# Kernel optimization log

Measured on AMD Instinct MI355X. Metric: run time of the kernel, lower is better.

Reference implementation:

```python
"""Hybrid diffusion / flow-matching backbone over latent tokens: 4 interleaved layers (S5, HGRN2, S5, HGRN2).

Each layer has one token mixer and then a squared-ReLU MLP. Every sub-layer uses sandwich RMSNorm and adaLN
(shift/scale/gate from SiLU(cond)). The context is an un-noised prefix that shares all layer weights. Context
tokens are modulated by c_ctx and read only context; latent tokens are modulated by c and read context + latent.
In the recurrent mixers each latent scan starts from the same-direction final context state.

Inputs : x (BATCH, SEQ, D_MODEL), c (BATCH, D_MODEL), ctx (BATCH, CTX_LEN, D_MODEL), c_ctx (D_MODEL,), weights.
Output : latent stream (BATCH, SEQ, D_MODEL).
"""
import math, functools
import jax, jax.numpy as jnp
from jax import lax

D_MODEL = 2048
BATCH = 1
SEQ = 8192
DEPTH = 4

GRID_W = 64
CTX_LEN = 256
N_MIXERS = 2
S5_GROUP = 16
S5_GROUPS = D_MODEL // S5_GROUP
S5_STATE = 64
S5_DT_MIN = 0.001
S5_DT_MAX = 0.1
HG_HEADS = 16
HG_DK = D_MODEL // HG_HEADS
HG_DV = D_MODEL // HG_HEADS
HG_CHUNK = 32
MLP_HIDDEN = 4 * D_MODEL
NORM_EPS = 1e-6


def rmsnorm(x, g):
    xf = x.astype(jnp.float32)
    y = xf * lax.rsqrt(jnp.mean(xf * xf, axis=-1, keepdims=True) + NORM_EPS)
    return (y * g.astype(jnp.float32)).astype(x.dtype)


def adaln(cond, w, b):
    return jnp.split(jax.nn.silu(cond) @ w + b, 6, axis=-1)


def modulate(h, shift, scale):
    return h * (1 + scale) + shift


def raster_to_colmajor(h):
    b, n, d = h.shape
    rows = n // GRID_W
    return h.reshape(b, rows, GRID_W, d).transpose(0, 2, 1, 3).reshape(b, n, d)


def colmajor_to_raster(h):
    b, n, d = h.shape
    rows = n // GRID_W
    return h.reshape(b, GRID_W, rows, d).transpose(0, 2, 1, 3).reshape(b, n, d)


def sq_relu_mlp(h, w1, w2):
    return jnp.square(jax.nn.relu(h @ w1)) @ w2


def s5_discretise(a_re, a_im, log_dt, b_re, b_im):
    lam = lax.complex(a_re.astype(jnp.float32), a_im.astype(jnp.float32))
    dt = jnp.exp(log_dt.astype(jnp.float32))[:, None]
    lam_bar = jnp.exp(lam * dt)
    b = lax.complex(b_re.astype(jnp.float32), b_im.astype(jnp.float32))
    b_bar = ((lam_bar - 1) / lam)[..., None] * b
    return lam_bar, b_bar


def _lin_rec_combine(e1, e2):
    a1, b1 = e1
    a2, b2 = e2
    return a1 * a2, a2 * b1 + b2


def s5_scan(u, lam_bar, b_bar, s0, reverse):
    bu = jnp.einsum('btgh,gph->btgp', u, b_bar)
    first = -1 if reverse else 0
    bu = bu.at[:, first].add(lam_bar * s0)
    a = jnp.broadcast_to(lam_bar, bu.shape)
    _, states = lax.associative_scan(_lin_rec_combine, (a, bu), axis=1, reverse=reverse)
    return states


def s5_mixer(h_ctx, h_lat, a_re, a_im, log_dt, b_re, b_im, c_re, c_im, d_skip, w_glu, ctx_out):
    def to_groups(h):
        return h.astype(jnp.float32).reshape(h.shape[0], h.shape[1], S5_GROUPS, S5_GROUP)

    u_ctx, u_lat = to_groups(h_ctx), to_groups(h_lat)
    uc_ctx, uc_lat = u_ctx.astype(jnp.complex64), u_lat.astype(jnp.complex64)
    d = d_skip.astype(jnp.float32).reshape(S5_GROUPS, S5_GROUP)
    y_lat = u_lat * d
    y_ctx = u_ctx * d if ctx_out else None
    s0 = jnp.zeros((h_lat.shape[0], S5_GROUPS, S5_STATE), jnp.complex64)
    for direction in range(2):
        reverse = direction == 1
        lam_bar, b_bar = s5_discretise(a_re[direction], a_im[direction], log_dt[direction],
                                       b_re[direction], b_im[direction])
        c_mat = lax.complex(c_re[direction].astype(jnp.float32), c_im[direction].astype(jnp.float32))
        st_ctx = s5_scan(uc_ctx, lam_bar, b_bar, s0, reverse)
        s_ctx_final = st_ctx[:, 0] if reverse else st_ctx[:, -1]
        st_lat = s5_scan(uc_lat, lam_bar, b_bar, s_ctx_final, reverse)
        y_lat = y_lat + jnp.einsum('btgp,ghp->btgh', st_lat, c_mat).real
        if ctx_out:
            y_ctx = y_ctx + jnp.einsum('btgp,ghp->btgh', st_ctx, c_mat).real

    def glu_out(y, h):
        z = jax.nn.gelu(y.reshape(h.shape).astype(h.dtype))
        a, g = jnp.split(z @ w_glu, 2, axis=-1)
        return a * jax.nn.sigmoid(g)

    return (glu_out(y_ctx, h_ctx) if ctx_out else None), glu_out(y_lat, h_lat)


def hgrn_project(h, w_in, with_query):
    def heads(t):
        return t.astype(jnp.float32).reshape(t.shape[0], t.shape[1], HG_HEADS, -1)
    if with_query:
        q, i, zf, zb, g = jnp.split(h @ w_in, 5, axis=-1)
        return heads(jax.nn.silu(q)), heads(i), heads(zf), heads(zb), g
    i, zf, zb = jnp.split(h @ w_in[:, D_MODEL:4 * D_MODEL], 3, axis=-1)
    return None, heads(i), heads(zf), heads(zb), None


def forget_gate(logit, lb):
    lb = lb.astype(jnp.float32).reshape(HG_HEADS, HG_DK)
    log_f = jnp.logaddexp(jax.nn.log_sigmoid(logit), jnp.log(lb) + jax.nn.log_sigmoid(-logit))
    k = (1 - lb) * jax.nn.sigmoid(-logit)
    return log_f, k


def chunked_gated_recurrence(q, k, v, logf, s0):
    b_, t, h, kd = k.shape
    n = t // HG_CHUNK

    def chunks(z):
        return z.reshape(b_, n, HG_CHUNK, h, z.shape[-1])

    k, v, logf = chunks(k), chunks(v), chunks(logf)
    cum = jnp.cumsum(logf, axis=2)
    cum_last = cum[:, :, -1]
    k_end = k * jnp.exp(cum_last[:, :, None] - cum)
    u = jnp.einsum('bnchk,bnchv->bnhkv', k_end, v)

    def step(s, inp):
        decay, inc = inp
        return decay[..., None] * s + inc, s

    s_fin, s_in = lax.scan(step, s0, (jnp.moveaxis(jnp.exp(cum_last), 1, 0), jnp.moveaxis(u, 1, 0)))
    if q is None:
        return None, s_fin
    s_in = jnp.moveaxis(s_in, 0, 1)
    q = chunks(q)
    qb = q * jnp.exp(cum)
    kb = k * jnp.exp(-cum)
    scores = jnp.einsum('bnchk,bnshk->bnhcs', qb, kb)
    mask = jnp.tril(jnp.ones((HG_CHUNK, HG_CHUNK), dtype=bool))
    scores = jnp.where(mask, scores, 0.0)
    o = jnp.einsum('bnhcs,bnshv->bnchv', scores, v) + jnp.einsum('bnchk,bnhkv->bnchv', qb, s_in)
    return o.reshape(b_, t, h, v.shape[-1]), s_fin


def hgrn_readout(o, g, o_norm, w_out):
    b_, t, h, dv = o.shape
    o = o * lax.rsqrt(jnp.mean(o * o, axis=-1, keepdims=True) + NORM_EPS)
    o = o.reshape(b_, t, h * dv) * o_norm.astype(jnp.float32)
    return (o.astype(g.dtype) * jax.nn.silu(g)) @ w_out


def hgrn_mixer(h_ctx, h_lat, w_in, lb_fwd, lb_bwd, o_norm, w_out, ctx_out):
    q_l, v_l, zf_l, zb_l, g_l = hgrn_project(h_lat, w_in, True)
    q_c, v_c, zf_c, zb_c, g_c = hgrn_project(h_ctx, w_in, ctx_out)
    s0 = jnp.zeros((h_lat.shape[0], HG_HEADS, HG_DK, HG_DV), jnp.float32)
    flip = functools.partial(jnp.flip, axis=1)
    o_lat, o_ctx = [], []
    for z_c, z_l, lb, reverse in ((zf_c, zf_l, lb_fwd, False), (zb_c, zb_l, lb_bwd, True)):
        orient = flip if reverse else (lambda z: z)
        logf_c, k_c = forget_gate(z_c, lb)
        logf_l, k_l = forget_gate(z_l, lb)
        oc, s_ctx = chunked_gated_recurrence(orient(q_c) if ctx_out else None, orient(k_c), orient(v_c),
                                             orient(logf_c), s0)
        ol, _ = chunked_gated_recurrence(orient(q_l), orient(k_l), orient(v_l), orient(logf_l), s_ctx)
        o_lat.append(orient(ol))
        if ctx_out:
            o_ctx.append(orient(oc))
    y_lat = hgrn_readout(o_lat[0] + o_lat[1], g_l, o_norm, w_out)
    y_ctx = hgrn_readout(o_ctx[0] + o_ctx[1], g_c, o_norm, w_out) if ctx_out else None
    return y_ctx, y_lat


def setup_inputs(seed: int = 0) -> dict:
    key = jax.random.key(seed)
    ks = iter(jax.random.split(key, 32))
    d = D_MODEL
    n_s5 = (DEPTH + N_MIXERS - 1) // N_MIXERS
    n_hg = DEPTH // N_MIXERS
    f32 = jnp.float32

    def nrm(shape, scale):
        return scale * jax.random.normal(next(ks), shape, f32)

    def gain(shape):
        return 1.0 + 0.05 * jax.random.normal(next(ks), shape, f32)

    return {
        "x": nrm((BATCH, SEQ, d), 1.0),
        "c": nrm((BATCH, d), 1.0),
        "ctx": nrm((BATCH, CTX_LEN, d), 1.0),
        "c_ctx": nrm((d,), 1.0),
        "w_mod": nrm((DEPTH, d, 6 * d), 0.5 * d ** -0.5),
        "b_mod": nrm((DEPTH, 6 * d), 0.02),
        "norm_mix_pre": gain((DEPTH, d)),
        "norm_mix_post": gain((DEPTH, d)),
        "norm_mlp_pre": gain((DEPTH, d)),
        "norm_mlp_post": gain((DEPTH, d)),
        "w_mlp_in": nrm((DEPTH, d, MLP_HIDDEN), d ** -0.5),
        "w_mlp_out": nrm((DEPTH, MLP_HIDDEN, d), MLP_HIDDEN ** -0.5),
        "s5_a_re": -0.5 + nrm((n_s5, 2, S5_GROUPS, S5_STATE), 0.01),
        "s5_a_im": math.pi * jnp.arange(S5_STATE, dtype=f32) + nrm((n_s5, 2, S5_GROUPS, S5_STATE), 0.01),
        "s5_log_dt": jax.random.uniform(next(ks), (n_s5, 2, S5_GROUPS), f32,
                                        math.log(S5_DT_MIN), math.log(S5_DT_MAX)),
        "s5_b_re": nrm((n_s5, 2, S5_GROUPS, S5_STATE, S5_GROUP), (2 * S5_GROUP) ** -0.5),
        "s5_b_im": nrm((n_s5, 2, S5_GROUPS, S5_STATE, S5_GROUP), (2 * S5_GROUP) ** -0.5),
        "s5_c_re": nrm((n_s5, 2, S5_GROUPS, S5_GROUP, S5_STATE), S5_STATE ** -0.5),
        "s5_c_im": nrm((n_s5, 2, S5_GROUPS, S5_GROUP, S5_STATE), S5_STATE ** -0.5),
        "s5_d": nrm((n_s5, d), 1.0),
        "s5_w_glu": nrm((n_s5, d, 2 * d), d ** -0.5),
        "hg_w_in": nrm((n_hg, d, 5 * d), d ** -0.5),
        "hg_lb_raw": nrm((2, n_hg, HG_HEADS * HG_DK), 0.1),
        "hg_o_norm": gain((n_hg, d)),
        "hg_w_out": nrm((n_hg, d, d), d ** -0.5),
    }


def reference(x, c, ctx, c_ctx, w_mod, b_mod, norm_mix_pre, norm_mix_post, norm_mlp_pre, norm_mlp_post,
              w_mlp_in, w_mlp_out, s5_a_re, s5_a_im, s5_log_dt, s5_b_re, s5_b_im, s5_c_re, s5_c_im, s5_d,
              s5_w_glu, hg_w_in, hg_lb_raw, hg_o_norm, hg_w_out):
    lb_w = jax.nn.softmax(hg_lb_raw.astype(jnp.float32), axis=1)
    lb = jnp.cumsum(lb_w, axis=1) - lb_w[:, :1]
    x_lat, x_ctx = x, ctx
    for layer in range(DEPTH):
        ctx_live = layer < DEPTH - 1
        j = layer // N_MIXERS
        sh1, sc1, gt1, sh2, sc2, gt2 = adaln(c, w_mod[layer], b_mod[layer])
        csh1, csc1, cgt1, csh2, csc2, cgt2 = adaln(c_ctx, w_mod[layer], b_mod[layer])
        h_lat = modulate(rmsnorm(x_lat, norm_mix_pre[layer]), sh1[:, None], sc1[:, None])
        h_ctx = modulate(rmsnorm(x_ctx, norm_mix_pre[layer]), csh1, csc1)
        if layer % N_MIXERS == 0:
            y_ctx, y_lat = s5_mixer(h_ctx, h_lat, s5_a_re[j], s5_a_im[j], s5_log_dt[j], s5_b_re[j], s5_b_im[j],
                                    s5_c_re[j], s5_c_im[j], s5_d[j], s5_w_glu[j], ctx_live)
        else:
            y_ctx, y_lat = hgrn_mixer(h_ctx, raster_to_colmajor(h_lat), hg_w_in[j], lb[0, j], lb[1, j],
                                      hg_o_norm[j], hg_w_out[j], ctx_live)
            y_lat = colmajor_to_raster(y_lat)
        x_lat = x_lat + gt1[:, None] * rmsnorm(y_lat, norm_mix_post[layer])
        h_lat = modulate(rmsnorm(x_lat, norm_mlp_pre[layer]), sh2[:, None], sc2[:, None])
        x_lat = x_lat + gt2[:, None] * rmsnorm(sq_relu_mlp(h_lat, w_mlp_in[layer], w_mlp_out[layer]),
                                               norm_mlp_post[layer])
        if ctx_live:
            x_ctx = x_ctx + cgt1 * rmsnorm(y_ctx, norm_mix_post[layer])
            h_ctx = modulate(rmsnorm(x_ctx, norm_mlp_pre[layer]), csh2, csc2)
            x_ctx = x_ctx + cgt2 * rmsnorm(sq_relu_mlp(h_ctx, w_mlp_in[layer], w_mlp_out[layer]),
                                           norm_mlp_post[layer])
    return x_lat
```

## Files before the change

### kernel.hip

```cpp
#include <hip/hip_runtime.h>
#include <cstdio>
#include <cstdint>
#define GAS __attribute__((address_space(1)))
#ifndef PG_WGM
#define PG_WGM 8
#endif
namespace pg8 {
#define PG8_LAS __attribute__((address_space(3)))
typedef unsigned short bf16_t;
typedef short bf16x8 __attribute__((ext_vector_type(8)));
typedef float f32x4 __attribute__((ext_vector_type(4)));
typedef unsigned u32x4 __attribute__((ext_vector_type(4)));
constexpr int BM = 256, BK = 64, HALF = 128, HTB = HALF * BK * 2  , STAGE_BYTES = 8 * HTB, NXCD = 8, WGM = PG_WGM;

__host__ __device__ __forceinline__ int lds_byte(int r, int c) { const int st = (r >> 4) * 2 + (c >> 5), rr = r & 15, cc = c & 31, ob = rr * 64 + cc * 2; return st * 1024 + (ob ^ (((ob >> 9) & 1) << 5)); }
__host__ __device__ __forceinline__ void stage_rc(int b, int& R, int& C) { const int st = b / 1024, sb = b % 1024, swz = sb ^ (((sb >> 9) & 1) << 5); R = (st >> 1) * 16 + swz / 64; C = (st & 1) * 32 + (swz % 64) / 2; }
__host__ __device__ __forceinline__ int perm32(int rho) { const int n = rho >> 4, i = rho & 15; return 8 * (i >> 2) + 4 * n + (i & 3); }

struct Unit { int pm, pn; };
struct Gemm { const bf16_t* A; const bf16_t* Bt; int M, N, K; };

struct StaticOrder {
    int nM, nN, nwg, G, c, wgm;
    __host__ __device__ void init(int M, int N, int G_, int c_, int wgm_ = WGM) { nM = M / BM; nN = N / BM; nwg = nM * nN; G = G_; c = c_; wgm = wgm_; }
// ... 517 lines not shown
            p0_transpose_item(AIN(21) + (size_t)l * DM * 10240, DM, 10240, (GAS bf16*)(WSP(WS_WIN)) + (size_t)l * 10240 * DM, 64 * kb, 64 * nb, 64 * nb, scr, F.lane); continue; } r -= T_IN;
        { const int l = r / I_OUT, q = r % I_OUT, nblk = DM / 64, qg = q >> 3, qw = q & 3, qk = (q >> 2) & 1, kb = 2 * (qg / (nblk / 4)) + qk, nb = 4 * (qg % (nblk / 4)) + qw;
            p0_transpose_item(AIN(24) + (size_t)l * DM * DM, DM, DM, (GAS bf16*)(WSP(WS_WOUT)) + (size_t)l * DM * DM, 64 * kb, 64 * nb, 64 * nb, scr, F.lane); }
    }
    __syncthreads();
    LAS float* sc = (LAS float*)(F.lds + RING_OFF);
    for (int i = F.tid; i < 2 * DM; i += NTHR) { const float v = i < DM ? AIN(1)[i] : AIN(3)[i - DM]; sc[i] = v / (1.0f + __expf(-v)); }
    __syncthreads();
    LAS float* red = sc + 2 * DM;
    GAS float* PART = (GAS float*)(WSP(WS_PART));
    for (int it = F.vcu; it < 4 * 16 * 12; it += F.G) {
        const int l = it / 192, q = it % 192, kc = q / 12, cb = q % 12;
        const int c4 = F.tid & 255, rh = F.tid >> 8, col = cb * 1024 + c4 * 4;
        const GAS float* wp = AIN(4) + ((size_t)l * DM + kc * 128 + rh * 64) * NMOD + col;
        f32x4 a0 = {0.f, 0.f, 0.f, 0.f}, a1 = {0.f, 0.f, 0.f, 0.f};
#pragma unroll 8
        for (int k = 0; k < 64; ++k) { const f32x4 w = *(const GAS f32x4*)(wp + (size_t)k * NMOD); const float s0 = sc[kc * 128 + rh * 64 + k], s1 = sc[DM + kc * 128 + rh * 64 + k];
            a0 += w * s0; a1 += w * s1; }
        if (rh == 1) { *(LAS f32x4*)(red + c4 * 8) = a0; *(LAS f32x4*)(red + c4 * 8 + 4) = a1; }
        __syncthreads();
        if (rh == 0) { a0 += *(LAS f32x4*)(red + c4 * 8); a1 += *(LAS f32x4*)(red + c4 * 8 + 4);
            GAS float* o = PART + ((size_t)(l * 16 + kc) * 2) * NMOD + col;
            *(GAS f32x4*)o = a0; *(GAS f32x4*)(o + NMOD) = a1; }
        __syncthreads();
    }
}
__device__ __forceinline__ void phase_p1(Frame& F, const Args& args) {
    relane(F);
    const GAS float* PART = (const GAS float*)(WSP(WS_PART)); GAS float* MOD = (GAS float*)(WSP(WS_MOD)); GAS float* LBV = (GAS float*)(WSP(WS_LBV));
    const int gt = F.vcu * NTHR + F.tid, NT = F.G * NTHR;
    for (int i = gt; i < 4 * 2 * NMOD; i += NT) { const int l = i / (2 * NMOD), r = i % (2 * NMOD), w = r / NMOD, col = r % NMOD;
        float s = AIN(5)[l * NMOD + col];
#pragma unroll
        for (int kc = 0; kc < 16; ++kc) s += PART[((size_t)(l * 16 + kc) * 2 + w) * NMOD + col];
        MOD[i] = s; }
    for (int i = gt; i < 2 * 2 * DM; i += NT) { const int j = i / (2 * DM), r = i % (2 * DM), d = r / DM, col = r % DM;
        const float r0 = AIN(22)[(d * 2 + 0) * DM + col], r1 = AIN(22)[(d * 2 + 1) * DM + col];
        const float mx = fmaxf(r0, r1), e0 = expf(r0 - mx), e1 = expf(r1 - mx), w0 = e0 / (e0 + e1), w1 = e1 / (e0 + e1);
        LBV[i] = (j == 0) ? (w0 - w0) : ((w0 + w1) - w0); }
}

#define THIN_ROW_BODY(PG, PGP, PPRE, PSH, PSC, LD4, YV) do { \
        if (MODE != 0) { float s_ = 0.f; \
            _Pragma("unroll") for (int j = 0; j < 8; ++j) { const f32x4 yv_ = YV(j); s_ += (yv_.x * yv_.x + yv_.y * yv_.y) + (yv_.z * yv_.z + yv_.w * yv_.w); } \
            const float rs_ = 1.0f / sqrtf(wave_sum(s_, ln_) * (1.0f / DM) + NEPS); \
            _Pragma("unroll") for (int j = 0; j < 8; ++j) { const f32x4 g_ = LD4(PG, j), gp_ = LD4(PGP, j); x[j] += g_ * ((YV(j) * rs_) * gp_); if (j & 1) asm volatile("" ::: "memory"); } } \
        if (MODE == 2) { _Pragma("unroll") for (int j = 0; j < 8; ++j) *(GAS f32x4*)(F.out + (size_t)r * DM + 4 * ln_ + 256 * j) = x[j]; } \
        else { _Pragma("unroll") for (int j = 0; j < 8; ++j) { v2u xo_; xo_.x = pkbf(x[j].x, x[j].y); xo_.y = pkbf(x[j].z, x[j].w); *(GAS v2u*)(Xo + (size_t)r * DM + 4 * ln_ + 256 * j) = xo_; } \
            float s_ = 0.f; \
            _Pragma("unroll") for (int j = 0; j < 8; ++j) s_ += (x[j].x * x[j].x + x[j].y * x[j].y) + (x[j].z * x[j].z + x[j].w * x[j].w); \
            const float rs_ = 1.0f / sqrtf(wave_sum(s_, ln_) * (1.0f / DM) + NEPS); \
            _Pragma("unroll") for (int j = 0; j < 8; ++j) { const f32x4 gp_ = LD4(PPRE, j), sh_ = LD4(PSH, j), sc_ = LD4(PSC, j); \
                const f32x4 h_ = ((x[j] * rs_) * gp_) * (sc_ + 1.0f) + sh_; v2u o_; o_.x = pkbf(h_.x, h_.y); o_.y = pkbf(h_.z, h_.w); \
                *(GAS v2u*)(H + (size_t)r * DM + 4 * ln_ + 256 * j) = o_; if (j & 1) asm volatile("" ::: "memory"); } } } while (0)
#define THIN_YF(j) (y[j])
#define THIN_YP(j) ((f32x4){bflo(yp[j].x), bfhi(yp[j].x), bflo(yp[j].y), bfhi(yp[j].y)})
#define THIN_LDG(P, j) (*(const GAS f32x4*)((P) + 4 * ln_ + 256 * (j)))
#define THIN_LDL(P, j) (*(const LAS f32x4*)((P) + 4 * ln_ + 256 * (j)))
template <int MODE, int CP, bool DRY = false>
__device__ __forceinline__ void thin_rn(Frame& F, const Args& args, const GAS bf16* Y  , const GAS float* Yc  , int nrows_, const GAS float* gpost, const GAS float* modp  , int gate_chunk,
                                        const GAS float* gpre, const GAS float* modh  , int sh_chunk, int sc_chunk) {
    relane(F);
    GAS bf16* X = (GAS bf16*)(WSP(WS_X)); GAS bf16* H = (GAS bf16*)(WSP(WS_H)); GAS bf16* Xo = DRY ? (GAS bf16*)(WSP(WS_REC)) : X;
    const int gw = F.vcu * NWAVES + F.wave, NGW = F.G * NWAVES, nrows = (MODE == 2) ? SEQ : nrows_;
    LAS float* PL = (LAS float*)(F.lds + RING_OFF);
    for (int i = F.tid; i < DM / 4; i += NTHR) {
        if (MODE != 0) { *(LAS f32x4*)(PL + 4 * i) = *(const GAS f32x4*)(modp + gate_chunk * DM + 4 * i); *(LAS f32x4*)(PL + DM + 4 * i) = *(const GAS f32x4*)(gpost + 4 * i); }
        if (MODE != 2) { *(LAS f32x4*)(PL + 2 * DM + 4 * i) = *(const GAS f32x4*)(gpre + 4 * i); *(LAS f32x4*)(PL + 3 * DM + 4 * i) = *(const GAS f32x4*)(modh + sh_chunk * DM + 4 * i); *(LAS f32x4*)(PL + 4 * DM + 4 * i) = *(const GAS f32x4*)(modh + sc_chunk * DM + 4 * i); }
    }
    __syncthreads();
    {
        f32x4 xn[8]; v2u xq[8], yn[8];
        const GAS float* xb0 = AIN(0);
#define THIN_PREF(rr) do { const int ln_ = opqv(F.lane); const int rc_ = (rr) < SEQ ? (rr) : SEQ - 1; if (MODE == 0) { _Pragma("unroll") for (int j = 0; j < 8; ++j) xn[j] = *(const GAS f32x4*)(xb0 + (size_t)rc_ * DM + 4 * ln_ + 256 * j); } \
            else { _Pragma("unroll") for (int j = 0; j < 8; ++j) xq[j] = *(const GAS v2u*)(X + (size_t)rc_ * DM + 4 * ln_ + 256 * j); } \
            if (MODE != 0) { _Pragma("unroll") for (int j = 0; j < 8; ++j) yn[j] = *(const GAS v2u*)(Y + (size_t)rc_ * DM + 4 * ln_ + 256 * j); } } while (0)
        THIN_PREF(gw);
        for (int r = gw; r < SEQ; r += NGW) {
            const int ln_ = opqv(F.lane);
            LAS float* PLr = PL + opqv(0);
            f32x4 x[8]; v2u yp[8];
#pragma unroll
            for (int j = 0; j < 8; ++j) { if (MODE == 0) x[j] = xn[j]; else { x[j] = (f32x4){bflo(xq[j].x), bfhi(xq[j].x), bflo(xq[j].y), bfhi(xq[j].y)}; yp[j] = yn[j]; } }
            THIN_PREF(r + NGW);
            THIN_ROW_BODY(PLr, PLr + DM, PLr + 2 * DM, PLr + 3 * DM, PLr + 4 * DM, THIN_LDL, THIN_YP);
        }
#undef THIN_PREF
    }
    for (int r = SEQ + gw; r < nrows; r += NGW) {
        const int ln_ = opqv(F.lane);
        f32x4 x[8], y[8];
#pragma unroll
        for (int j = 0; j < 8; ++j) { if (MODE == 0) x[j] = *(const GAS f32x4*)(AIN(2) + (size_t)(r - SEQ) * DM + 4 * ln_ + 256 * j);
            else { const v2u t = *(const GAS v2u*)(X + (size_t)r * DM + 4 * ln_ + 256 * j); x[j] = (f32x4){bflo(t.x), bfhi(t.x), bflo(t.y), bfhi(t.y)}; } }
        if (MODE != 0) {
#pragma unroll
            for (int j = 0; j < 8; ++j) y[j] = *(const GAS f32x4*)(Yc + (size_t)(r - SEQ) * DM + 4 * ln_ + 256 * j);
#pragma unroll
            for (int k = 1; k < CP; ++k) { asm volatile("" ::: "memory");
#pragma unroll
                for (int j = 0; j < 8; ++j) y[j] += *(const GAS f32x4*)(Yc + ((size_t)k * CTXL + (r - SEQ)) * DM + 4 * ln_ + 256 * j); }
        }
        const GAS float* gt = modp + NMOD + gate_chunk * DM; const GAS float* shp = modh + NMOD + sh_chunk * DM; const GAS float* scp = modh + NMOD + sc_chunk * DM;
        THIN_ROW_BODY(gt, gpost, gpre, shp, scp, THIN_LDG, THIN_YF);
    }
}
__device__ __forceinline__ float gelu_tanh(float x) { const float u = 1.5957691216f * (x + 0.044715f * x * x * x); return x / (1.0f + __expf(-u)); }
__device__ __forceinline__ void phase_a2(Frame& F, const Args& args) {
    relane(F);
    const GAS v4u* yf = (const GAS v4u*)(WSP(WS_OF)); const GAS v4u* yb = (const GAS v4u*)(WSP(WS_OB)); GAS v4u* z = (GAS v4u*)(WSP(WS_Z));
    const size_t n = (size_t)MTOT * DM / 8;
    for (size_t i = (size_t)F.vcu * NTHR + F.tid; i < n; i += (size_t)F.G * NTHR) {
        const v4u a = yf[i], b = yb[i]; v4u o;
#pragma unroll
        for (int j = 0; j < 4; ++j) { const float lo = gelu_tanh(bflo(a[j]) + bflo(b[j])), hi = gelu_tanh(bfhi(a[j]) + bfhi(b[j])); o[j] = pkbf(lo, hi); }
        z[i] = o; }
}
__device__ __forceinline__ void phase_a4(Frame& F, const Args& args, const GAS float* onorm) {
    relane(F);
    const GAS bf16* OFp = (const GAS bf16*)(WSP(WS_OF)); const GAS bf16* OBp = (const GAS bf16*)(WSP(WS_OB)); const GAS bf16* SG = (const GAS bf16*)(WSP(WS_SG)); GAS bf16* Z = (GAS bf16*)(WSP(WS_Z));
    const int gw = F.vcu * NWAVES + F.wave, NGW = F.G * NWAVES;
    for (int r = gw; r < MTOT; r += NGW) {
#pragma unroll
        for (int j = 0; j < 8; ++j) { const size_t off = (size_t)r * DM + 4 * F.lane + 256 * j;
            const v2u a = *(const GAS v2u*)(OFp + off), b = *(const GAS v2u*)(OBp + off);
            const f32x4 o = {bflo(a.x) + bflo(b.x), bfhi(a.x) + bfhi(b.x), bflo(a.y) + bflo(b.y), bfhi(a.y) + bfhi(b.y)};
            float s = (o.x * o.x + o.y * o.y) + (o.z * o.z + o.w * o.w);
#pragma unroll
            for (int d = 1; d < 32; d <<= 1) s += xshfl(s, F.lane, d);
            const float rs = 1.0f / sqrtf(s * (1.0f / 128.0f) + NEPS);
            const f32x4 gn = *(const GAS f32x4*)(onorm + 4 * F.lane + 256 * j); const v2u sg = *(const GAS v2u*)(SG + off);
            v2u w; w.x = pkbf(o.x * rs * gn.x * bflo(sg.x), o.y * rs * gn.y * bfhi(sg.x)); w.y = pkbf(o.z * rs * gn.z * bflo(sg.y), o.w * rs * gn.w * bfhi(sg.y));
            *(GAS v2u*)(Z + off) = w; }
    }
}

constexpr int S5_W8 = 0, S5_FB = 32768, S5_V8 = 32768, S5_T8 = 65536, S5_PAR = 98304;
constexpr int S5P_LAMP = 0, S5P_BB = 4608, S5P_CM = 4608 + 8192, S5P_L72 = 4608 + 16384, S5P_DSK = S5P_L72 + 512;
constexpr int S5_NSTEP = 9, S5_SLEN = 72;
__device__ __forceinline__ f32x2 cmul(f32x2 a, f32x2 b) { return (f32x2){a.x * b.x - a.y * b.y, a.x * b.y + a.y * b.x}; }
__device__ __forceinline__ int s5_row(int pos, int d) { if (pos < CTXL) return SEQ + (d ? CTXL - 1 - pos : pos); const int r = pos - CTXL; return d ? SEQ - 1 - r : r; }

__device__ __forceinline__ void phase_s5(Frame& F, const Args& args, int j) {
    relane(F);
    LAS unsigned char* L = F.lds + RING_OFF;
    LAS f32x2* LAMP = (LAS f32x2*)(L + S5_PAR + S5P_LAMP); LAS f32x2* BB = (LAS f32x2*)(L + S5_PAR + S5P_BB); LAS f32x2* CM = (LAS f32x2*)(L + S5_PAR + S5P_CM);
    LAS f32x2* L72 = (LAS f32x2*)(L + S5_PAR + S5P_L72); LAS float* DSK = (LAS float*)(L + S5_PAR + S5P_DSK);
    LAS f32x2* FB = (LAS f32x2*)(L + S5_FB);
    const int tid = F.tid, lane = F.lane, wave = F.wave, nl = lane & 15, q = lane >> 4;
    for (int it = F.vcu; it < 256; it += F.G) {
        const int g = it >> 1, d = it & 1, pi = (j * 2 + d) * 128 + g;
        const GAS bf16* H = (const GAS bf16*)(WSP(WS_H)) + g * 16;
        GAS bf16* Yo = (GAS bf16*)(opq(F.ws) + (d == 0 ? WS_OF : WS_OB)) + g * 16;
        if (tid < 64) {
            const int p = tid;
            const float dt = expf(AIN(14)[pi]); const float ar = AIN(12)[pi * 64 + p], ai = AIN(13)[pi * 64 + p];
            const float xr = ar * dt, yi = ai * dt;
            float tt = yi * 0.15915494309189535f; tt -= rintf(tt); const float ang = tt * 6.283185307179586f;
            const float cs = cosf(ang), sn = sinf(ang), ex = expf(xr), em1 = expm1f(xr), sh = sinf(0.5f * ang);
            const f32x2 lam1 = {ex * cs, ex * sn};
            const float nr = em1 * cs - 2.0f * sh * sh, ni = ex * sn;
            const float den = 1.0f / (ar * ar + ai * ai);
            const f32x2 kap = {(nr * ar + ni * ai) * den, (ni * ar - nr * ai) * den};
            f32x2 z = {1.0f, 0.0f};
#pragma unroll
            for (int k = 0; k < 9; ++k) { LAMP[k * 64 + p] = z; if (k < 8) z = cmul(z, lam1); }
            f32x2 z72 = z;
#pragma unroll
            for (int k = 0; k < 8; ++k) z72 = cmul(z72, z);
            L72[p] = z72;
#pragma unroll
            for (int h = 0; h < 16; ++h) { const f32x2 b = {AIN(15)[((size_t)pi * 64 + p) * 16 + h], AIN(16)[((size_t)pi * 64 + p) * 16 + h]}; BB[p * 16 + h] = cmul(kap, b); }
        }
        for (int i = tid; i < 1024; i += NTHR) { CM[i] = (f32x2){AIN(17)[(size_t)pi * 1024 + i], AIN(18)[(size_t)pi * 1024 + i]}; }
        if (tid < 16) DSK[tid] = (d == 0) ? AIN(19)[j * DM + g * 16 + tid] : 0.0f;
        __syncthreads();
#pragma unroll
        for (int i = 0; i < 4; ++i) {
            const int f = (tid >> 6) + 8 * i, mb = f >> 2, ks = f & 3, p = 16 * (mb >> 1) + nl, part = mb & 1, jj = 2 * ks + (q >> 1), h0 = 8 * (q & 1);
            const f32x2 lp = LAMP[(7 - jj) * 64 + p];
            float v[8];
#pragma unroll
            for (int e = 0; e < 8; ++e) { const f32x2 z = cmul(lp, BB[p * 16 + h0 + e]); v[e] = part ? z.y : z.x; }
            v4u o; o.x = pkbf(v[0], v[1]); o.y = pkbf(v[2], v[3]); o.z = pkbf(v[4], v[5]); o.w = pkbf(v[6], v[7]);
            *(LAS v4u*)(L + S5_W8 + (f * 64 + lane) * 16) = o;
        }
        __syncthreads();
        const int n = 16 * wave + nl, pos0 = S5_SLEN * n;
#define S5_LOADU(U, b) do { _Pragma("unroll") for (int ks = 0; ks < 4; ++ks) { int pos = pos0 + 8 * (b) + 2 * ks + (q >> 1); asm volatile("" : "+v"(pos)); const bool ok = pos < MTOT; \
            const int row = s5_row(ok ? pos : 0, d); v4u w = *(const GAS v4u*)(H + (size_t)row * DM + 8 * (q & 1)); if (!ok) w = (v4u){0u, 0u, 0u, 0u}; U[ks] = __builtin_bit_cast(bf16x8, w); } } while (0)
#define S5_AFRAG(base, f) (*(const LAS bf16x8*)(L + (base) + (f) * 1024 + lofs))
#define S5_MFMA(a, b, c) __builtin_amdgcn_mfma_f32_16x16x32_bf16((a), (b), (c), 0, 0, 0)
#define S5_UPDATE() do { _Pragma("unroll") for (int t = 0; t < 4; ++t) { const LAS f32x4* lp_ = (const LAS f32x4*)(L + S5_PAR + S5P_LAMP + (8 * 64 + 16 * t) * 8 + zofs + q * 32); const f32x4 la_ = lp_[0], lb_ = lp_[1]; \
            const float l8r_[4] = {la_[0], la_[2], lb_[0], lb_[2]}, l8i_[4] = {la_[1], la_[3], lb_[1], lb_[3]}; \
            _Pragma("unroll") for (int r = 0; r < 4; ++r) { \
            const float nr_ = l8r_[r] * Sre[t][r] - l8i_[r] * Sim[t][r] + acc[2 * t][r], ni_ = l8r_[r] * Sim[t][r] + l8i_[r] * Sre[t][r] + acc[2 * t + 1][r]; Sre[t][r] = nr_; Sim[t][r] = ni_; } } } while (0)
        f32x4 Sre[4], Sim[4];
#pragma unroll
        for (int t = 0; t < 4; ++t) { Sre[t] = (f32x4){0.f, 0.f, 0.f, 0.f}; Sim[t] = (f32x4){0.f, 0.f, 0.f, 0.f}; }
        {
            bf16x8 U[4]; S5_LOADU(U, 0);
            for (int b = 0; b < S5_NSTEP; ++b) {
                int lofs = lane * 16; asm volatile("" : "+v"(lofs)); int zofs = 0; asm volatile("" : "+v"(zofs));
                bf16x8 Un[4];
                if (b + 1 < S5_NSTEP) S5_LOADU(Un, b + 1); else { _Pragma("unroll") for (int ks = 0; ks < 4; ++ks) Un[ks] = U[ks]; }
                f32x4 acc[8];
#pragma unroll
                for (int mb = 0; mb < 8; ++mb) { acc[mb] = (f32x4){0.f, 0.f, 0.f, 0.f};
#pragma unroll
                    for (int ks = 0; ks < 4; ++ks) acc[mb] = S5_MFMA(S5_AFRAG(S5_W8, mb * 4 + ks), U[ks], acc[mb]);
                    if (mb & 1) asm volatile("" ::: "memory"); }
                S5_UPDATE();
#pragma unroll
                for (int ks = 0; ks < 4; ++ks) U[ks] = Un[ks];
            }
        }
#pragma unroll
        for (int t = 0; t < 4; ++t) { LAS f32x4* o = (LAS f32x4*)(FB + n * 64 + 16 * t + 4 * q);
            o[0] = (f32x4){Sre[t][0], Sim[t][0], Sre[t][1], Sim[t][1]}; o[1] = (f32x4){Sre[t][2], Sim[t][2], Sre[t][3], Sim[t][3]}; }
        __syncthreads();
        if (wave == 0) {
            const f32x2 l72 = L72[lane]; f32x2 I = {0.f, 0.f};
            for (int n0 = 0; n0 < 128; n0 += 8) {
                f32x2 fv[8];
#pragma unroll
                for (int k = 0; k < 8; ++k) fv[k] = FB[(n0 + k) * 64 + lane];
#pragma unroll
                for (int k = 0; k < 8; ++k) { FB[(n0 + k) * 64 + lane] = I; I = cmul(l72, I) + fv[k]; }
            }
        }
        __syncthreads();
#pragma unroll
        for (int t = 0; t < 4; ++t) { const LAS f32x4* o = (const LAS f32x4*)(FB + n * 64 + 16 * t + 4 * q); const f32x4 a = o[0], b = o[1];
            Sre[t] = (f32x4){a[0], a[2], b[0], b[2]}; Sim[t] = (f32x4){a[1], a[3], b[1], b[3]}; }
        __syncthreads();
#pragma unroll
        for (int i = 0; i < 4; ++i) {
            const int f = (tid >> 6) + 8 * i, im = f >> 2, ks = f & 3, h = nl;
            float v[8];
#pragma unroll
            for (int e = 0; e < 4; ++e) { const int p = 16 * ks + 4 * q + e; const f32x2 z = cmul(CM[h * 64 + p], LAMP[(im + 1) * 64 + p]); v[e] = z.x; v[4 + e] = -z.y; }
            v4u o; o.x = pkbf(v[0], v[1]); o.y = pkbf(v[2], v[3]); o.z = pkbf(v[4], v[5]); o.w = pkbf(v[6], v[7]);
            *(LAS v4u*)(L + S5_V8 + (f * 64 + lane) * 16) = o;
        }
        {
            const int dg = tid >> 6, h = nl, jl = q >> 1, h0 = 8 * (q & 1), lag = dg - jl;
            float v[8];
#pragma unroll
            for (int e = 0; e < 8; ++e) v[e] = 0.f;
            if (lag >= 0) {
                for (int p = 0; p < 64; ++p) { const f32x2 cl = cmul(CM[h * 64 + p], LAMP[lag * 64 + p]);
#pragma unroll
                    for (int e = 0; e < 8; ++e) { const f32x2 b = BB[p * 16 + h0 + e]; v[e] += cl.x * b.x - cl.y * b.y; } }
                if (lag == 0) {
#pragma unroll
                    for (int e = 0; e < 8; ++e) if (h0 + e == h) v[e] += DSK[h];
                }
            }
            v4u o; o.x = pkbf(v[0], v[1]); o.y = pkbf(v[2], v[3]); o.z = pkbf(v[4], v[5]); o.w = pkbf(v[6], v[7]);
            *(LAS v4u*)(L + S5_T8 + (dg * 64 + lane) * 16) = o;
        }
        __syncthreads();
        {
            bf16x8 U[4]; S5_LOADU(U, 0);
            for (int b = 0; b < S5_NSTEP; ++b) {
                int lofs = lane * 16; asm volatile("" : "+v"(lofs)); int zofs = 0; asm volatile("" : "+v"(zofs));
                bf16x8 Un[4];
                if (b + 1 < S5_NSTEP) S5_LOADU(Un, b + 1); else { _Pragma("unroll") for (int ks = 0; ks < 4; ++ks) Un[ks] = U[ks]; }
                bf16x8 BS[4];
#pragma unroll
                for (int ks = 0; ks < 4; ++ks) { v4u w; w.x = pkbf(Sre[ks][0], Sre[ks][1]); w.y = pkbf(Sre[ks][2], Sre[ks][3]); w.z = pkbf(Sim[ks][0], Sim[ks][1]); w.w = pkbf(Sim[ks][2], Sim[ks][3]); BS[ks] = __builtin_bit_cast(bf16x8, w); }
#pragma unroll
                for (int mb = 0; mb < 8; ++mb) {
                    f32x4 y = {0.f, 0.f, 0.f, 0.f};
#pragma unroll
                    for (int ks = 0; ks < 4; ++ks) if (2 * ks <= mb) y = S5_MFMA(S5_AFRAG(S5_T8, mb - 2 * ks), U[ks], y);
#pragma unroll
                    for (int ks = 0; ks < 4; ++ks) y = S5_MFMA(S5_AFRAG(S5_V8, mb * 4 + ks), BS[ks], y);
                    asm volatile("" ::: "memory");
                    int pos = pos0 + 8 * b + mb; asm volatile("" : "+v"(pos));
                    if (pos < MTOT) { v2u o; o.x = pkbf(y[0], y[1]); o.y = pkbf(y[2], y[3]); *(GAS v2u*)(Yo + (size_t)s5_row(pos, d) * DM + 4 * q) = o; }
                }
                f32x4 acc[8];
#pragma unroll
                for (int mb = 0; mb < 8; ++mb) { acc[mb] = (f32x4){0.f, 0.f, 0.f, 0.f};
#pragma unroll
                    for (int ks = 0; ks < 4; ++ks) acc[mb] = S5_MFMA(S5_AFRAG(S5_W8, mb * 4 + ks), U[ks], acc[mb]);
                    if (mb & 1) asm volatile("" ::: "memory"); }
                S5_UPDATE();
#pragma unroll
                for (int ks = 0; ks < 4; ++ks) U[ks] = Un[ks];
            }
        }
        __syncthreads();
#undef S5_LOADU
#undef S5_AFRAG
#undef S5_MFMA
#undef S5_UPDATE
    }
}
constexpr int HG_QP = 272;
constexpr int HG_KP = 64;
constexpr int HGR_QB = 0, HGR_KE = 8704, HGR_VT = HGR_KE + 128 * HG_KP, HGR_SC = HGR_VT + 128 * HG_KP, HGR_DEC = HGR_SC + 2048;
constexpr int HGL1_KB = 110592  , HGL1_TOT = 128000  ;
constexpr int HGL_RECB = 0  , HGL_OB = 110592  ;
constexpr int HG_OP = 272;
constexpr int HG_NCH = 33, HG_NCHT = 264;
__device__ __forceinline__ int hg_row(int p, int d) { if (p < CTXL) return SEQ + (d ? CTXL - 1 - p : p); int n = p - CTXL; if (d) n = SEQ - 1 - n; return (n & 127) * 64 + (n >> 7); }
#define HG_MFMA(a, b, c) __builtin_amdgcn_mfma_f32_16x16x32_bf16((a), (b), (c), 0, 0, 0)
#define HG_STATE_STEP(RB, vt) do { _Pragma("unroll") for (int mb = 0; mb < 8; ++mb) { \
        const bf16x8 a_ = *(const LAS bf16x8*)(L + (RB) + HGR_KE + (16 * mb + r16) * HG_KP + qd * 16 + zofs); \
        const f32x4 u_ = HG_MFMA(a_, vt, ((f32x4){0.f, 0.f, 0.f, 0.f})); \
        const f32x4 dc_ = *(const LAS f32x4*)(L + (RB) + HGR_DEC + (16 * mb + 4 * qd) * 4 + zofs); S[mb] = dc_ * S[mb] + u_; } } while (0)

constexpr int HGP_REC = HGR_DEC + 512;
constexpr int HGP_KB = 2 * HGP_REC, HGP_TOT = HGP_KB + 2 * 8704, HGP_OB = HGP_TOT + 4096, HGP_END = HGP_OB + 2 * 32 * HG_OP;
static_assert(HGP_END <= RING_BYTES, "HGRN pass LDS");
template <bool FULL>
__device__ __forceinline__ void hg_pass(Frame& F, const Args& args) {
    relane(F);
    LAS unsigned char* L = F.lds + RING_OFF;
    const int wave = F.wave;
    LAS float* TOTS = (LAS float*)(L + HGP_TOT);
#define HG_TIDS() int tid = F.tid; asm volatile("" : "+v"(tid)); const int lane = tid & 63, r16 = lane & 15, qd = lane >> 4, kk = tid & 127, sq = tid >> 7, kl = kk & 31, pcol = (kk & ~31) + 8 * ((kl >> 2) & 3) + 4 * (kl >> 4) + (kl & 3); (void)r16; (void)qd; (void)pcol; (void)lane
    for (int it = F.vcu; it < 256; it += F.G) {
        const int hd = it >> 4, d = (it >> 3) & 1, sg = it & 7, hdd = hd * 2 + d;
        const GAS bf16* LG = (const GAS bf16*)(opq(F.ws) + (d ? WS_LB : WS_LF)) + hd * 128;
        const GAS bf16* Qp = (const GAS bf16*)(WSP(WS_Q)) + hd * 128; const GAS bf16* Vp = (const GAS bf16*)(WSP(WS_V)) + hd * 128;
        GAS bf16* O = (GAS bf16*)(opq(F.ws) + (d ? WS_OB : WS_OF)) + hd * 128;
        f32x4 S[8];
#pragma unroll
        for (int mb = 0; mb < 8; ++mb) S[mb] = (f32x4){0.f, 0.f, 0.f, 0.f};
        if (FULL) { HG_TIDS();
            f32x4 P[8], fv[8], dv[8];
// ... 168 lines not shown
        for (int g = 0; g < 4; ++g) Y[(size_t)(row + g) * DM + 32 * ct + 16 * wc + r] = acc[0][g] * pg8::sigmoid_f(acc[1][g]);
    }
};
struct CtxPart {
    GAS float* YP;
    __device__ __forceinline__ int brow(int ct, int nb, int r) const { return 64 * ct + 16 * nb + r; }
    __device__ __forceinline__ void store(const f32x4 (&acc)[2], int row, int ct, int ks, int r, int wc) const {
#pragma unroll
        for (int t = 0; t < 2; ++t)
#pragma unroll
            for (int g = 0; g < 4; ++g) YP[((size_t)ks * CTXL + row + g) * DM + 64 * ct + 16 * (wc + 2 * t) + r] = acc[t][g];
    }
};
struct CtxHgIn {
    GAS bf16* Q; size_t hstride; GAS bf16* LF; size_t fstride; const GAS float* lbv;
    __device__ __forceinline__ int brow(int ct, int nb, int r) const { return 80 * ct + 16 * nb + r; }
    __device__ __forceinline__ void store(const f32x4 (&acc)[5], int row, int ct, int ks, int r, int  ) const {
#pragma unroll
        for (int nb = 0; nb < 5; ++nb) { const int col = 80 * ct + 16 * nb + r, typ = col >> 11, cc = col & 2047;
            if (typ == 2 || typ == 3) { const float lb = lbv[(typ - 2) * 2048 + cc], llb = lb > 0.f ? logf(lb) : 0.f; GAS bf16* O = LF + (size_t)(typ - 2) * fstride;
#pragma unroll
                for (int g = 0; g < 4; ++g) O[(size_t)(SEQ + row + g) * DM + cc] = (bf16)(pkbf(pg8::logf_gate(acc[nb][g], lb, llb), 0.f) & 0xffffu);
            } else { GAS bf16* O = Q + (size_t)((typ >> 2) * 2 + (typ & 1)) * hstride;
#pragma unroll
                for (int g = 0; g < 4; ++g) { const float v = acc[nb][g], w = typ == 1 ? v : pg8::silu_f(v); O[(size_t)(SEQ + row + g) * DM + cc] = (bf16)(pkbf(w, 0.f) & 0xffffu); } }
        }
    }
};

#if MK_PER_PHASE
#define IN(k) (args.ph_lo <= (k) && (k) < args.ph_hi)
#else
#define IN(k) true
#endif
#define SEAM(k) do { if (IN(k) && IN((k) + 1)) { if (!MK_PER_PHASE) xcd_barrier(bar); } } while (0)
#define MOD ((const GAS float*)(WSP(WS_MOD)))
#define Hb ((const GAS bf16*)(WSP(WS_H)))
#define Zb ((const GAS bf16*)(WSP(WS_Z)))
#define HIDb ((const GAS bf16*)(WSP(WS_HID)))
#define Y1 ((GAS bf16*)(WSP(WS_Y1)))
#define Y2 ((GAS bf16*)(WSP(WS_Y2)))
#define YP1 ((GAS float*)(WSP(WS_YP1)))
#define YP2 ((GAS float*)(WSP(WS_YP2)))
#define CTXLIVE (pair == 0)

template <int pair>
__device__ __forceinline__ void layer_pair(Frame& F, const Args& args, const XcdBarrier& bar) {
        const int base = 2 + 16 * pair, l0 = 2 * pair, l1 = l0 + 1, j = pair;
        relane(F); F.ws = opq(F.ws);
#define mod0 (MOD + (size_t)l0 * 2 * NMOD)
#define mod1 (MOD + (size_t)l1 * 2 * NMOD)
#define modp (MOD + (size_t)(l0 - 1) * 2 * NMOD)
        if (IN(base + 0)) {
            if (pair == 0) thin_rn<0, 1>(F, args, nullptr, nullptr, MTOT, nullptr, nullptr, 0, AIN(6) + l0 * DM, mod0, 0, 1);
            else { if (REP_RN) { thin_rn<1, 4, true>(F, args, Y2, YP2, MTOT, AIN(9) + (l0 - 1) * DM, modp, 5, AIN(6) + l0 * DM, mod0, 0, 1); } thin_rn<1, 4>(F, args, Y2, YP2, MTOT, AIN(9) + (l0 - 1) * DM, modp, 5, AIN(6) + l0 * DM, mod0, 0, 1); }
        } SEAM(base + 0);
        if (IN(base + 1)) {
            for (int rep = 0; rep <= REP_S5; ++rep) phase_s5(F, args, j);
        } SEAM(base + 1);
        if (IN(base + 2)) { for (int rep = 0; rep <= REP_THIN; ++rep) phase_a2(F, args); } SEAM(base + 2);
        if (IN(base + 3)) {
            pg8::Gemm g{(gen_cbf)(Zb), (gen_cbf)((const GAS bf16*)(WSP(WS_WGLU)) + (size_t)j * 4096 * DM), SEQ, 4096, DM}; pg8::StaticOrder S; S.init(SEQ, 4096, F.G, PG_CID, WGM_GLU);
            pg8::EpiGlu E{Y1, DM};
            for (int rep = 0; rep <= REP_GEMM + REP_GGLU; ++rep)
            pg8::gemm_phase<pg8::EpiGlu, pg8::StaticOrder, PG_ALIGN, PG_SP2>(F.lds + RING_OFF, g, S, E);
            { CtxGlu CE{YP1}; for (int rep = 0; rep <= REP_CTX; ++rep) ctx_gemm<64, 4, 1, 4>(F, Zb + (size_t)SEQ * DM, (const GAS bf16*)(WSP(WS_WGLU)) + (size_t)j * 4096 * DM, DM, 64, CE); }
        } SEAM(base + 3);
        if (IN(base + 4)) { if (REP_RN) { thin_rn<1, 1, true>(F, args, Y1, YP1, MTOT, AIN(7) + l0 * DM, mod0, 2, AIN(8) + l0 * DM, mod0, 3, 4); } thin_rn<1, 1>(F, args, Y1, YP1, MTOT, AIN(7) + l0 * DM, mod0, 2, AIN(8) + l0 * DM, mod0, 3, 4); } SEAM(base + 4);
        if (IN(base + 5)) {
            pg8::Gemm g{(gen_cbf)(Hb), (gen_cbf)((const GAS bf16*)(WSP(WS_W1)) + (size_t)l0 * HID * DM), SEQ, HID, DM}; pg8::StaticOrder S; S.init(SEQ, HID, F.G, PG_CID, WGM_IN);
            pg8::EpiRelu2 E{(GAS bf16*)(WSP(WS_HID)), HID};
            for (int rep = 0; rep <= REP_GEMM + REP_GIN; ++rep)
            pg8::gemm_phase<pg8::EpiRelu2, pg8::StaticOrder, PG_ALIGN, PG_SP2>(F.lds + RING_OFF, g, S, E);
            { CtxRelu2 CE{(GAS bf16*)(WSP(WS_HID))}; for (int rep = 0; rep <= REP_CTX; ++rep) ctx_gemm<128, 4, 1, 4>(F, Hb + (size_t)SEQ * DM, (const GAS bf16*)(WSP(WS_W1)) + (size_t)l0 * HID * DM, DM, 128, CE); }
        } SEAM(base + 5);
        if (IN(base + 6)) {
            pg8::Gemm g{(gen_cbf)(HIDb), (gen_cbf)((const GAS bf16*)(WSP(WS_W2)) + (size_t)l0 * DM * HID), SEQ, DM, HID}; pg8::StaticOrder S; S.init(SEQ, DM, F.G, PG_CID, WGM_OUT);
            pg8::EpiBf16P E{Y2, DM};
            for (int rep = 0; rep <= REP_GEMM + REP_GOUT; ++rep)
            pg8::gemm_phase<pg8::EpiBf16P, pg8::StaticOrder, PG_ALIGN, PG_SP2>(F.lds + RING_OFF, g, S, E);
            { CtxPart CE{YP2}; for (int rep = 0; rep <= REP_CTX; ++rep) ctx_gemm<128, 4, 4, 4>(F, HIDb + (size_t)SEQ * HID, (const GAS bf16*)(WSP(WS_W2)) + (size_t)l0 * DM * HID, HID, 32, CE); }
        } SEAM(base + 6);
        if (IN(base + 7)) { if (REP_RN) { thin_rn<1, 4, true>(F, args, Y2, YP2, MTOT, AIN(9) + l0 * DM, mod0, 5, AIN(6) + l1 * DM, mod1, 0, 1); } thin_rn<1, 4>(F, args, Y2, YP2, MTOT, AIN(9) + l0 * DM, mod0, 5, AIN(6) + l1 * DM, mod1, 0, 1); } SEAM(base + 7);
        if (IN(base + 8)) {
            pg8::Gemm g{(gen_cbf)(Hb), (gen_cbf)((const GAS bf16*)(WSP(WS_WIN)) + (size_t)j * 10240 * DM), SEQ, 10240, DM}; pg8::StaticOrder S; S.init(SEQ, 10240, F.G, PG_CID, WGM_HG);
            pg8::EpiHgIn E{(GAS bf16*)(WSP(WS_Q)), (WS_V - WS_Q) / 2, (GAS bf16*)(WSP(WS_LF)), (WS_LB - WS_LF) / 2, (const GAS float*)(WSP(WS_LBV)) + (size_t)j * 2 * DM};
            static_assert(WS_SG - WS_V == WS_V - WS_Q, "Q|V|SG equally spaced");
            for (int rep = 0; rep <= REP_GEMM + REP_GHG; ++rep)
            pg8::gemm_phase<pg8::EpiHgIn, pg8::StaticOrder, PG_ALIGN, PG_SP2>(F.lds + RING_OFF, g, S, E);
#if defined(REP_GHG_CHEAP)
            { pg8::EpiBf16P E2{(GAS bf16*)(WSP(WS_REC)), 10240}; pg8::gemm_phase<pg8::EpiBf16P, pg8::StaticOrder, PG_ALIGN, PG_SP2>(F.lds + RING_OFF, g, S, E2); }
#endif
            { CtxHgIn CE{(GAS bf16*)(WSP(WS_Q)), (WS_V - WS_Q) / 2, (GAS bf16*)(WSP(WS_LF)), (WS_LB - WS_LF) / 2, (const GAS float*)(WSP(WS_LBV)) + (size_t)j * 2 * DM}; for (int rep = 0; rep <= REP_CTX; ++rep) ctx_gemm<128, 5, 1, 8>(F, Hb + (size_t)SEQ * DM, (const GAS bf16*)(WSP(WS_WIN)) + (size_t)j * 10240 * DM, DM, 128, CE); }
        } SEAM(base + 8);
        for (int rep = 0; rep <= REP_HG; ++rep) {
        for (int rep1 = 0; rep1 <= REP_R1; ++rep1) { if (IN(base + 9)) { phase_hg_r1(F, args); } SEAM(base + 9); }
        for (int rep2 = 0; rep2 <= REP_R2; ++rep2) { if (IN(base + 10)) { phase_hg_r2(F, args); } SEAM(base + 10); }
        }
        if (IN(base + 11)) { for (int rep = 0; rep <= REP_THIN; ++rep) phase_a4(F, args, AIN(23) + j * DM); } SEAM(base + 11);
        if (IN(base + 12)) {
            pg8::Gemm g{(gen_cbf)(Zb), (gen_cbf)((const GAS bf16*)(WSP(WS_WOUT)) + (size_t)j * DM * DM), SEQ, DM, DM}; pg8::StaticOrder S; S.init(SEQ, DM, F.G, PG_CID, WGM_OP);
            pg8::EpiBf16P E{Y1, DM};
            for (int rep = 0; rep <= REP_GEMM + REP_GOUT; ++rep)
            pg8::gemm_phase<pg8::EpiBf16P, pg8::StaticOrder, PG_ALIGN, PG_SP2>(F.lds + RING_OFF, g, S, E);
            if (CTXLIVE) { CtxPart CE{YP1}; for (int rep = 0; rep <= REP_CTX; ++rep) ctx_gemm<128, 4, 4, 4>(F, Zb + (size_t)SEQ * DM, (const GAS bf16*)(WSP(WS_WOUT)) + (size_t)j * DM * DM, DM, 32, CE); }
        } SEAM(base + 12);
        if (IN(base + 13)) { if (REP_RN) { thin_rn<1, 4, true>(F, args, Y1, YP1, (pair == 1 ? SEQ : MTOT), AIN(7) + l1 * DM, mod1, 2, AIN(8) + l1 * DM, mod1, 3, 4); } thin_rn<1, 4>(F, args, Y1, YP1, (pair == 1 ? SEQ : MTOT), AIN(7) + l1 * DM, mod1, 2, AIN(8) + l1 * DM, mod1, 3, 4); } SEAM(base + 13);
        if (IN(base + 14)) {
// ... 60 lines not shown
```

Baseline: 4.189 ms.

## Store S5 input/output in group-major layout and transpose back in GELU phase

The norm phase feeding the S5 mixer now writes H in a group-major layout ([group][row][16]), so each S5 group's scan reads and writes contiguous 32-byte rows instead of strided 16-element slices of 2048-wide rows. The S5 outputs are stored the same way, and the GELU combine phase transposes them back to row-major through a double-buffered LDS tile before writing Z. This is meant to cut the strided, poorly coalesced global traffic in the sequential scan. It adds a block barrier per tile in the GELU phase and changes the meaning of H for any other reader.

```diff
diff --git a/kernel.hip b/kernel.hip
--- a/kernel.hip
+++ b/kernel.hip
@@ -593,12 +593,12 @@
             const float rs_ = 1.0f / sqrtf(wave_sum(s_, ln_) * (1.0f / DM) + NEPS); \
             _Pragma("unroll") for (int j = 0; j < 8; ++j) { const f32x4 gp_ = LD4(PPRE, j), sh_ = LD4(PSH, j), sc_ = LD4(PSC, j); \
                 const f32x4 h_ = ((x[j] * rs_) * gp_) * (sc_ + 1.0f) + sh_; v2u o_; o_.x = pkbf(h_.x, h_.y); o_.y = pkbf(h_.z, h_.w); \
-                *(GAS v2u*)(H + (size_t)r * DM + 4 * ln_ + 256 * j) = o_; if (j & 1) asm volatile("" ::: "memory"); } } } while (0)
+                if (HGM) *(GAS v2u*)(H + ((size_t)((ln_ >> 2) + 16 * j) * MTOT + r) * 16 + 4 * (ln_ & 3)) = o_; else *(GAS v2u*)(H + (size_t)r * DM + 4 * ln_ + 256 * j) = o_; if (j & 1) asm volatile("" ::: "memory"); } } } while (0)
 #define THIN_YF(j) (y[j])
 #define THIN_YP(j) ((f32x4){bflo(yp[j].x), bfhi(yp[j].x), bflo(yp[j].y), bfhi(yp[j].y)})
 #define THIN_LDG(P, j) (*(const GAS f32x4*)((P) + 4 * ln_ + 256 * (j)))
 #define THIN_LDL(P, j) (*(const LAS f32x4*)((P) + 4 * ln_ + 256 * (j)))
-template <int MODE, int CP, bool DRY = false>
+template <int MODE, int CP, bool DRY = false, bool HGM = false>
 __device__ __forceinline__ void thin_rn(Frame& F, const Args& args, const GAS bf16* Y  , const GAS float* Yc  , int nrows_, const GAS float* gpost, const GAS float* modp  , int gate_chunk,
                                         const GAS float* gpre, const GAS float* modh  , int sh_chunk, int sc_chunk) {
     relane(F);
@@ -649,13 +649,23 @@
 __device__ __forceinline__ float gelu_tanh(float x) { const float u = 1.5957691216f * (x + 0.044715f * x * x * x); return x / (1.0f + __expf(-u)); }
 __device__ __forceinline__ void phase_a2(Frame& F, const Args& args) {
     relane(F);
-    const GAS v4u* yf = (const GAS v4u*)(WSP(WS_OF)); const GAS v4u* yb = (const GAS v4u*)(WSP(WS_OB)); GAS v4u* z = (GAS v4u*)(WSP(WS_Z));
-    const size_t n = (size_t)MTOT * DM / 8;
-    for (size_t i = (size_t)F.vcu * NTHR + F.tid; i < n; i += (size_t)F.G * NTHR) {
-        const v4u a = yf[i], b = yb[i]; v4u o;
+    const GAS bf16* yf = (const GAS bf16*)(WSP(WS_OF)); const GAS bf16* yb = (const GAS bf16*)(WSP(WS_OB)); GAS bf16* z = (GAS bf16*)(WSP(WS_Z));
+    LAS unsigned char* L = F.lds + RING_OFF;
+    const int lane = F.lane, wave = F.wave, rl = lane >> 1, hf = lane & 1, rr = lane >> 4, c16 = lane & 15;
+    int it = 0;
+    for (int u = F.vcu; u < (MTOT / 32) * 16; u += F.G, ++it) {
+        const int rb = u >> 4, gb = u & 15, g = gb * 8 + wave, r0 = rb * 32;
+        const size_t off = ((size_t)g * MTOT + r0 + rl) * 16 + 8 * hf;
+        const v4u a = *(const GAS v4u*)(yf + off), b = *(const GAS v4u*)(yb + off); v4u o;
 #pragma unroll
         for (int j = 0; j < 4; ++j) { const float lo = gelu_tanh(bflo(a[j]) + bflo(b[j])), hi = gelu_tanh(bfhi(a[j]) + bfhi(b[j])); o[j] = pkbf(lo, hi); }
-        z[i] = o; }
+        LAS unsigned char* T = L + (it & 1) * (32 * 272);
+        *(LAS v4u*)(T + rl * 272 + wave * 32 + hf * 16) = o;
+        __syncthreads();
+        const v4u w = *(const LAS v4u*)(T + (4 * wave + rr) * 272 + c16 * 16);
+        *(GAS v4u*)(z + (size_t)(r0 + 4 * wave + rr) * DM + gb * 128 + c16 * 8) = w;
+    }
+    __syncthreads();
 }
 __device__ __forceinline__ void phase_a4(Frame& F, const Args& args, const GAS float* onorm) {
     relane(F);
@@ -691,8 +701,8 @@
     const int tid = F.tid, lane = F.lane, wave = F.wave, nl = lane & 15, q = lane >> 4;
     for (int it = F.vcu; it < 256; it += F.G) {
         const int g = it >> 1, d = it & 1, pi = (j * 2 + d) * 128 + g;
-        const GAS bf16* H = (const GAS bf16*)(WSP(WS_H)) + g * 16;
-        GAS bf16* Yo = (GAS bf16*)(opq(F.ws) + (d == 0 ? WS_OF : WS_OB)) + g * 16;
+        const GAS bf16* H = (const GAS bf16*)(WSP(WS_H)) + (size_t)g * MTOT * 16;
+        GAS bf16* Yo = (GAS bf16*)(opq(F.ws) + (d == 0 ? WS_OF : WS_OB)) + (size_t)g * MTOT * 16;
         if (tid < 64) {
             const int p = tid;
             const float dt = expf(AIN(14)[pi]); const float ar = AIN(12)[pi * 64 + p], ai = AIN(13)[pi * 64 + p];
@@ -729,7 +739,7 @@
         __syncthreads();
         const int n = 16 * wave + nl, pos0 = S5_SLEN * n;
 #define S5_LOADU(U, b) do { _Pragma("unroll") for (int ks = 0; ks < 4; ++ks) { int pos = pos0 + 8 * (b) + 2 * ks + (q >> 1); asm volatile("" : "+v"(pos)); const bool ok = pos < MTOT; \
-            const int row = s5_row(ok ? pos : 0, d); v4u w = *(const GAS v4u*)(H + (size_t)row * DM + 8 * (q & 1)); if (!ok) w = (v4u){0u, 0u, 0u, 0u}; U[ks] = __builtin_bit_cast(bf16x8, w); } } while (0)
+            const int row = s5_row(ok ? pos : 0, d); v4u w = *(const GAS v4u*)(H + (size_t)row * 16 + 8 * (q & 1)); if (!ok) w = (v4u){0u, 0u, 0u, 0u}; U[ks] = __builtin_bit_cast(bf16x8, w); } } while (0)
 #define S5_AFRAG(base, f) (*(const LAS bf16x8*)(L + (base) + (f) * 1024 + lofs))
 #define S5_MFMA(a, b, c) __builtin_amdgcn_mfma_f32_16x16x32_bf16((a), (b), (c), 0, 0, 0)
 #define S5_UPDATE() do { _Pragma("unroll") for (int t = 0; t < 4; ++t) { const LAS f32x4* lp_ = (const LAS f32x4*)(L + S5_PAR + S5P_LAMP + (8 * 64 + 16 * t) * 8 + zofs + q * 32); const f32x4 la_ = lp_[0], lb_ = lp_[1]; \
@@ -820,7 +830,7 @@
                     for (int ks = 0; ks < 4; ++ks) y = S5_MFMA(S5_AFRAG(S5_V8, mb * 4 + ks), BS[ks], y);
                     asm volatile("" ::: "memory");
                     int pos = pos0 + 8 * b + mb; asm volatile("" : "+v"(pos));
-                    if (pos < MTOT) { v2u o; o.x = pkbf(y[0], y[1]); o.y = pkbf(y[2], y[3]); *(GAS v2u*)(Yo + (size_t)s5_row(pos, d) * DM + 4 * q) = o; }
+                    if (pos < MTOT) { v2u o; o.x = pkbf(y[0], y[1]); o.y = pkbf(y[2], y[3]); *(GAS v2u*)(Yo + (size_t)s5_row(pos, d) * 16 + 4 * q) = o; }
                 }
                 f32x4 acc[8];
 #pragma unroll
@@ -1095,8 +1105,8 @@
 #define mod1 (MOD + (size_t)l1 * 2 * NMOD)
 #define modp (MOD + (size_t)(l0 - 1) * 2 * NMOD)
         if (IN(base + 0)) {
-            if (pair == 0) thin_rn<0, 1>(F, args, nullptr, nullptr, MTOT, nullptr, nullptr, 0, AIN(6) + l0 * DM, mod0, 0, 1);
-            else { if (REP_RN) { thin_rn<1, 4, true>(F, args, Y2, YP2, MTOT, AIN(9) + (l0 - 1) * DM, modp, 5, AIN(6) + l0 * DM, mod0, 0, 1); } thin_rn<1, 4>(F, args, Y2, YP2, MTOT, AIN(9) + (l0 - 1) * DM, modp, 5, AIN(6) + l0 * DM, mod0, 0, 1); }
+            if (pair == 0) thin_rn<0, 1, false, true>(F, args, nullptr, nullptr, MTOT, nullptr, nullptr, 0, AIN(6) + l0 * DM, mod0, 0, 1);
+            else { if (REP_RN) { thin_rn<1, 4, true, true>(F, args, Y2, YP2, MTOT, AIN(9) + (l0 - 1) * DM, modp, 5, AIN(6) + l0 * DM, mod0, 0, 1); } thin_rn<1, 4, false, true>(F, args, Y2, YP2, MTOT, AIN(9) + (l0 - 1) * DM, modp, 5, AIN(6) + l0 * DM, mod0, 0, 1); }
         } SEAM(base + 0);
         if (IN(base + 1)) {
             for (int rep = 0; rep <= REP_S5; ++rep) phase_s5(F, args, j);
```

After: 4.151 ms. No clear change (-0.9%).
